# Kernel optimization log

Measured on AMD Instinct MI355X. Metric: run time of the kernel, lower is better.

The kernel has to match this reference:

```python
import math
import jax
import jax.numpy as jnp
from jax import lax

D_MODEL = 1024
BATCH = 32
SEQ = 2048
DEPTH = 2
DEC_BATCH = 16
DEC_SEQ = 64
PAST_LEN = 1024

CHUNK = 64
N_MIXERS = 2
N_ATTN_LAYERS = (DEPTH + 1) // 2
N_SSM_LAYERS = DEPTH // 2
N_HEADS = 16
N_KV_HEADS = 4
HEAD_DIM = D_MODEL // N_HEADS
Q_PER_KV = N_HEADS // N_KV_HEADS
QKV_DIM = (N_HEADS + 2 * N_KV_HEADS) * HEAD_DIM
ROT_DIM = HEAD_DIM // 4
ROPE_THETA = 500000.0
WINDOW = 128
BAND_CHUNKS = WINDOW // CHUNK
GROUP_SIZE = 16
N_GROUPS = D_MODEL // GROUP_SIZE
STATE_DIM = 64
D_FF = 2816
CONV_WIDTH = 3
NORM_EPS = 1e-6
NEG_INF = -1e30


def rms_norm(x, g):
    x32 = x.astype(jnp.float32)
    y = x32 * lax.rsqrt(jnp.mean(x32 * x32, axis=-1, keepdims=True) + NORM_EPS) * g.astype(jnp.float32)
    return y.astype(x.dtype)


def partial_rope(x, pos):
    half = ROT_DIM // 2
    inv_freq = jnp.power(jnp.float32(ROPE_THETA), -jnp.arange(half, dtype=jnp.float32) * (2.0 / ROT_DIM))
    ang = pos.astype(jnp.float32)[:, None] * inv_freq[None, :]
    cos = jnp.cos(ang)[None, :, None, :]
    sin = jnp.sin(ang)[None, :, None, :]
    xf = x.astype(jnp.float32)
    x1 = xf[..., :half]
    x2 = xf[..., half:ROT_DIM]
    out = jnp.concatenate([x1 * cos - x2 * sin, x2 * cos + x1 * sin, xf[..., ROT_DIM:]], axis=-1)
    return out.astype(x.dtype)


def qkv_project(h, w_qkv, b_qkv, pos):
    b, t, _ = h.shape
    qkv = h @ w_qkv + b_qkv
    nq = N_HEADS * HEAD_DIM
    nk = N_KV_HEADS * HEAD_DIM
    q = qkv[..., :nq].reshape(b, t, N_HEADS, HEAD_DIM)
    k = qkv[..., nq:nq + nk].reshape(b, t, N_KV_HEADS, HEAD_DIM)
    v = qkv[..., nq + nk:].reshape(b, t, N_KV_HEADS, HEAD_DIM)
    return partial_rope(q, pos), partial_rope(k, pos), v


def sink_softmax(s, sink, mask=None):
    if mask is not None:
        s = jnp.where(mask, s, NEG_INF)
    m = jnp.maximum(jnp.max(s, axis=-1, keepdims=True), sink)
    p = jnp.exp(s - m)
    return p / (jnp.sum(p, axis=-1, keepdims=True) + jnp.exp(sink - m))


def attn_prompt(h, w_qkv, b_qkv, sinks, w_o, b_o):
    b, s_len, _ = h.shape
    n_c = s_len // CHUNK
    q, k, v = qkv_project(h, w_qkv, b_qkv, jnp.arange(s_len))
    qb = q.reshape(b, n_c, CHUNK, N_KV_HEADS, Q_PER_KV, HEAD_DIM)
    pad = ((0, 0), (BAND_CHUNKS * CHUNK, 0), (0, 0), (0, 0))
    kp = jnp.pad(k, pad).reshape(b, n_c + BAND_CHUNKS, CHUNK, N_KV_HEADS, HEAD_DIM)
    vp = jnp.pad(v, pad).reshape(b, n_c + BAND_CHUNKS, CHUNK, N_KV_HEADS, HEAD_DIM)
    kb = jnp.concatenate([kp[:, j:j + n_c] for j in range(BAND_CHUNKS + 1)], axis=2)
    vb = jnp.concatenate([vp[:, j:j + n_c] for j in range(BAND_CHUNKS + 1)], axis=2)
    sc = jnp.einsum('bnqhgd,bnkhd->bnhgqk', qb, kb).astype(jnp.float32) * (HEAD_DIM ** -0.5)
    key_pos = (jnp.arange(n_c)[:, None] - BAND_CHUNKS) * CHUNK + jnp.arange((BAND_CHUNKS + 1) * CHUNK)[None, :]
    mask = (key_pos >= 0)[None, :, None, None, None, :]
    sink = sinks.astype(jnp.float32).reshape(N_KV_HEADS, Q_PER_KV)[None, None, :, :, None, None]
    p = sink_softmax(sc, sink, mask)
    o = jnp.einsum('bnhgqk,bnkhd->bnqhgd', p.astype(vb.dtype), vb).reshape(b, s_len, D_MODEL)
    return o @ w_o + b_o, k[:, -WINDOW:], v[:, -WINDOW:]


def attn_sample(h, ck, cv, w_qkv, b_qkv, sinks, w_o, b_o):
    b, t, _ = h.shape
    q, k, v = qkv_project(h, w_qkv, b_qkv, PAST_LEN + jnp.arange(t))
    kk = jnp.concatenate([ck.astype(k.dtype), k], axis=1)
    vv = jnp.concatenate([cv.astype(v.dtype), v], axis=1)
    qg = q.reshape(b, t, N_KV_HEADS, Q_PER_KV, HEAD_DIM)
    sc = jnp.einsum('bqhgd,bkhd->bhgqk', qg, kk).astype(jnp.float32) * (HEAD_DIM ** -0.5)
    sink = sinks.astype(jnp.float32).reshape(N_KV_HEADS, Q_PER_KV)[None, :, :, None, None]
    p = sink_softmax(sc, sink)
    o = jnp.einsum('bhgqk,bkhd->bqhgd', p.astype(vv.dtype), vv).reshape(b, t, D_MODEL)
    w_rows = ck.shape[1]
    return o @ w_o + b_o, kk[:, -w_rows:], vv[:, -w_rows:]


def _affine_combine(e1, e2):
    ar1, ai1, br1, bi1 = e1
    ar2, ai2, br2, bi2 = e2
    return (ar2 * ar1 - ai2 * ai1,
            ar2 * ai1 + ai2 * ar1,
            ar2 * br1 - ai2 * bi1 + br2,
            ar2 * bi1 + ai2 * br1 + bi2)


def s5_discretize(lam_re, lam_im, log_dt, b_re, b_im):
    lr = lam_re.astype(jnp.float32)
    li = lam_im.astype(jnp.float32)
    dt = jnp.exp(log_dt.astype(jnp.float32))[:, None]
    mag = jnp.exp(lr * dt)
    lbar_re = mag * jnp.cos(li * dt)
    lbar_im = mag * jnp.sin(li * dt)
    nr = lbar_re - 1.0
    ni = lbar_im
    den = lr * lr + li * li
    cr = (nr * lr + ni * li) / den
    ci = (ni * lr - nr * li) / den
    br = b_re.astype(jnp.float32)
    bi = b_im.astype(jnp.float32)
    bbar_re = cr[..., None] * br - ci[..., None] * bi
    bbar_im = cr[..., None] * bi + ci[..., None] * br
    return lbar_re, lbar_im, bbar_re, bbar_im


def s5_mixer(h, h0_re, h0_im, lam_re, lam_im, log_dt, b_re, b_im, c_re, c_im, d_skip, w_glu, b_glu):
    b, t, _ = h.shape
    blk = min(t, CHUNK)
    n_blk = t // blk
    u = h.astype(jnp.float32).reshape(b, n_blk, blk, N_GROUPS, GROUP_SIZE).transpose(1, 0, 2, 3, 4)
    lr, li, bbr, bbi = s5_discretize(lam_re, lam_im, log_dt, b_re, b_im)
    cr = c_re.astype(jnp.float32)
    ci = c_im.astype(jnp.float32)

    def block(carry, u_blk):
        hr, hi = carry
        xr = jnp.einsum('blgi,gpi->blgp', u_blk, bbr)
        xi = jnp.einsum('blgi,gpi->blgp', u_blk, bbi)
        xr = xr.at[:, 0].add(lr * hr - li * hi)
        xi = xi.at[:, 0].add(lr * hi + li * hr)
        ar = jnp.broadcast_to(lr, xr.shape)
        ai = jnp.broadcast_to(li, xi.shape)
        _, _, sr, si = lax.associative_scan(_affine_combine, (ar, ai, xr, xi), axis=1)
        y = jnp.einsum('blgp,gip->blgi', sr, cr) - jnp.einsum('blgp,gip->blgi', si, ci)
        return (sr[:, -1], si[:, -1]), y

    (hr, hi), ys = lax.scan(block, (h0_re.astype(jnp.float32), h0_im.astype(jnp.float32)), u)
    y = ys.transpose(1, 0, 2, 3, 4).reshape(b, t, D_MODEL) + d_skip.astype(jnp.float32) * h.astype(jnp.float32)
    z = jax.nn.gelu(y).astype(h.dtype)
    ag = z @ w_glu + b_glu
    out = ag[..., :D_MODEL] * jax.nn.sigmoid(ag[..., D_MODEL:])
    return out, hr, hi


def conv_ffn(h, prev, w_up, conv_w, conv_b, w_down):
    t = h.shape[1]
    up = h @ w_up
    full = jnp.concatenate([prev.astype(up.dtype), up], axis=1)
    c = conv_b
    for j in range(CONV_WIDTH):
        c = c + conv_w[j] * full[:, j:j + t]
    y = (jax.nn.gelu(c[..., :D_FF]) * c[..., D_FF:]) @ w_down
    return y, full[:, -(CONV_WIDTH - 1):]


def setup_inputs(seed: int = 0) -> dict:
    key = jax.random.key(seed)
    ks = iter(jax.random.split(key, 40))
    f32 = jnp.float32

    def nrm(shape, scale=1.0):
        return jax.random.normal(next(ks), shape, f32) * scale

    na, ns = N_ATTN_LAYERS, N_SSM_LAYERS
    win_rows = min(WINDOW, PAST_LEN)
    lam_im = jnp.pi * jnp.arange(STATE_DIM, dtype=f32)[None, None, :] + nrm((ns, N_GROUPS, STATE_DIM), 0.01)
    return {
        'x_prompt': nrm((BATCH, SEQ, D_MODEL)),
        'x_sample': nrm((DEC_BATCH, DEC_SEQ, D_MODEL)),
        'cache_k': nrm((na, DEC_BATCH, win_rows, N_KV_HEADS, HEAD_DIM)),
        'cache_v': nrm((na, DEC_BATCH, win_rows, N_KV_HEADS, HEAD_DIM)),
        'state_ssm_re': nrm((ns, DEC_BATCH, N_GROUPS, STATE_DIM), 0.5),
        'state_ssm_im': nrm((ns, DEC_BATCH, N_GROUPS, STATE_DIM), 0.5),
        'cache_conv': nrm((DEPTH, DEC_BATCH, CONV_WIDTH - 1, 2 * D_FF)),
        'g_pre_mix': 1.0 + nrm((DEPTH, D_MODEL), 0.05),
        'g_post_mix': 1.0 + nrm((DEPTH, D_MODEL), 0.05),
        'g_pre_ffn': 1.0 + nrm((DEPTH, D_MODEL), 0.05),
        'g_post_ffn': 1.0 + nrm((DEPTH, D_MODEL), 0.05),
        'w_qkv': nrm((na, D_MODEL, QKV_DIM), D_MODEL ** -0.5),
        'b_qkv': nrm((na, QKV_DIM), 0.02),
        'attn_sinks': nrm((na, N_HEADS), 0.5),
        'w_o': nrm((na, D_MODEL, D_MODEL), D_MODEL ** -0.5),
        'b_o': nrm((na, D_MODEL), 0.02),
        'ssm_lam_re': -0.5 + nrm((ns, N_GROUPS, STATE_DIM), 0.01),
        'ssm_lam_im': lam_im,
        'ssm_log_dt': jax.random.uniform(next(ks), (ns, N_GROUPS), f32, math.log(1e-3), math.log(1e-1)),
        'ssm_b_re': nrm((ns, N_GROUPS, STATE_DIM, GROUP_SIZE), (2 * GROUP_SIZE) ** -0.5),
        'ssm_b_im': nrm((ns, N_GROUPS, STATE_DIM, GROUP_SIZE), (2 * GROUP_SIZE) ** -0.5),
        'ssm_c_re': nrm((ns, N_GROUPS, GROUP_SIZE, STATE_DIM), (2 * STATE_DIM) ** -0.5),
        'ssm_c_im': nrm((ns, N_GROUPS, GROUP_SIZE, STATE_DIM), (2 * STATE_DIM) ** -0.5),
        'ssm_d': nrm((ns, D_MODEL)),
        'w_glu': nrm((ns, D_MODEL, 2 * D_MODEL), D_MODEL ** -0.5),
        'b_glu': nrm((ns, 2 * D_MODEL), 0.02),
        'w_up': nrm((DEPTH, D_MODEL, 2 * D_FF), D_MODEL ** -0.5),
        'conv_w': nrm((DEPTH, CONV_WIDTH, 2 * D_FF), CONV_WIDTH ** -0.5),
        'conv_b': nrm((DEPTH, 2 * D_FF), 0.02),
        'w_down': nrm((DEPTH, D_FF, D_MODEL), D_FF ** -0.5),
    }


def reference(x_prompt, x_sample, cache_k, cache_v, state_ssm_re, state_ssm_im, cache_conv,
              g_pre_mix, g_post_mix, g_pre_ffn, g_post_ffn,
              w_qkv, b_qkv, attn_sinks, w_o, b_o,
              ssm_lam_re, ssm_lam_im, ssm_log_dt, ssm_b_re, ssm_b_im, ssm_c_re, ssm_c_im, ssm_d, w_glu, b_glu,
              w_up, conv_w, conv_b, w_down):
    xp, xs = x_prompt, x_sample
    bp = xp.shape[0]
    k_p, v_p, k_s, v_s = [], [], [], []
    re_p, im_p, re_s, im_s = [], [], [], []
    conv_p, conv_s = [], []
    for i in range(DEPTH):
        j = i // N_MIXERS
        hp = rms_norm(xp, g_pre_mix[i])
        hs = rms_norm(xs, g_pre_mix[i])
        if i % N_MIXERS == 0:
            mp, kpi, vpi = attn_prompt(hp, w_qkv[j], b_qkv[j], attn_sinks[j], w_o[j], b_o[j])
            ms, ksi, vsi = attn_sample(hs, cache_k[j], cache_v[j], w_qkv[j], b_qkv[j], attn_sinks[j], w_o[j], b_o[j])
            k_p.append(kpi)
            v_p.append(vpi)
            k_s.append(ksi)
            v_s.append(vsi)
        else:
            ssm_params = (ssm_lam_re[j], ssm_lam_im[j], ssm_log_dt[j], ssm_b_re[j], ssm_b_im[j],
                          ssm_c_re[j], ssm_c_im[j], ssm_d[j], w_glu[j], b_glu[j])
            h0 = jnp.zeros((bp, N_GROUPS, STATE_DIM), jnp.float32)
            mp, hrp, hip = s5_mixer(hp, h0, h0, *ssm_params)
            ms, hrs, his = s5_mixer(hs, state_ssm_re[j], state_ssm_im[j], *ssm_params)
            re_p.append(hrp)
            im_p.append(hip)
            re_s.append(hrs)
# ... rest of the reference not shown
```

## Files before the change

### kernel.hip

```cpp
#include <hip/hip_runtime.h>
#include <hip/hip_cooperative_groups.h>
#include <cstdio>
#include <cstdint>
namespace cg = cooperative_groups;

#define LAS __attribute__((address_space(3)))
typedef unsigned short bf16_t;
typedef short bf16x8 __attribute__((ext_vector_type(8)));
typedef short s16x4 __attribute__((ext_vector_type(4)));
typedef float f32x4 __attribute__((ext_vector_type(4)));
typedef float f32x16 __attribute__((ext_vector_type(16)));
typedef unsigned u32x4 __attribute__((ext_vector_type(4)));
typedef unsigned u32x2 __attribute__((ext_vector_type(2)));

constexpr int DM = 1024, NB = 32, SEQ = 2048, MP = NB * SEQ, DB = 16, DS = 64, MS = DB * DS, MT = MP + MS;
constexpr int QKVD = 1536, FF = 2816, FF2 = 5632, NSEG = MT / 64;
constexpr int KVROWS = MP + DB * 192;
constexpr float EPS = 1e-6f, LOG2E = 1.4426950408889634f, QSCALE = 0.125f * 1.4426950408889634f;
constexpr size_t O_Y = 0, O_KP = (size_t)MT * DM, O_VP = O_KP + (size_t)NB * 128 * 256, O_KS = O_VP + (size_t)NB * 128 * 256, O_VS = O_KS + (size_t)DB * 128 * 256,
                 O_REP = O_VS + (size_t)DB * 128 * 256, O_IMP = O_REP + NB * 4096, O_RES = O_IMP + NB * 4096, O_IMS = O_RES + DB * 4096,
                 O_CP = O_IMS + DB * 4096, O_CS = O_CP + (size_t)2 * NB * 2 * FF2, O_END = O_CS + (size_t)2 * DB * 2 * FF2;
constexpr size_t MiB = 1u << 20;
constexpr size_t WS_WQKV = 1 * MiB, WS_WO = 4 * MiB, WS_WGLU = 6 * MiB, WS_WUP = 10 * MiB, WS_WDN = 32 * MiB, WS_ROPE = 43 * MiB, WS_SS = 44 * MiB,
                 WS_A = 54 * MiB, WS_MB = 185 * MiB, WS_E = 316 * MiB, WS_G = 406 * MiB, WS_Q = WS_G, WS_K = WS_G + 132 * MiB, WS_V = WS_K + 34 * MiB, WS_X16 = WS_G + 358 * MiB, WS_SACC = WS_X16 + 131 * MiB, WS_END = WS_SACC + 44 * MiB;
// ... 343 lines not shown
#pragma unroll 8
    for (int i = 0; i < 32; ++i) { const int kk = 2 * i + (lane >> 5); scr[kk * 33 + (lane & 31)] = W[(size_t)(k0 + kk) * N + n0 + (lane & 31)]; }
    asm volatile("s_waitcnt lgkmcnt(0)" ::: "memory");
    int r0 = n0;
    if (pair_half > 0) { const int half = n0 / pair_half, c = n0 % pair_half; r0 = 256 * (c / 128) + 128 * half + (c % 128); }
    const int c = lane & 7;
#pragma unroll
    for (int j = 0; j < 4; ++j) { const int n = (lane >> 3) + 8 * j; const LAS float* s = scr + (8 * c) * 33 + n;
        u32x4 o; o.x = pk2(s[0 * 33], s[1 * 33]); o.y = pk2(s[2 * 33], s[3 * 33]); o.z = pk2(s[4 * 33], s[5 * 33]); o.w = pk2(s[6 * 33], s[7 * 33]);
        *(u32x4*)(WT + (size_t)(r0 + n) * K + k0 + 8 * c) = o; }
    asm volatile("s_waitcnt lgkmcnt(0)" ::: "memory");
}

template <bool HAS_M, bool HAS_NEXT, bool XIN_F32, bool XOUT_F32, bool M_F32 = false>
__device__ __forceinline__ void row_pass(const void* xin, void* xout, const bf16_t* mrow, const float* ssrow, int nslots, const float* gpost, const float* gnext, bf16_t* arow, int lane, const float* saccrow = nullptr, const float* mbias = nullptr) {
    f32x4 v[4];
#pragma unroll
    for (int j = 0; j < 4; ++j) {
        if constexpr (XIN_F32) v[j] = *((const f32x4*)xin + lane + 64 * j);
        else { const u32x2 xw = *((const u32x2*)xin + lane + 64 * j); v[j][0] = __uint_as_float(xw.x << 16); v[j][1] = __uint_as_float(xw.x & 0xffff0000u); v[j][2] = __uint_as_float(xw.y << 16); v[j][3] = __uint_as_float(xw.y & 0xffff0000u); }
    }
    if constexpr (HAS_M) {
        f32x4 mv[4]; float s;
        if constexpr (M_F32) {
            s = 0.f;
#pragma unroll
            for (int j = 0; j < 4; ++j) { mv[j] = mbias ? *((const f32x4*)mbias + lane + 64 * j) : (f32x4){0.f, 0.f, 0.f, 0.f};
                for (int sl = 0; sl < nslots; ++sl) mv[j] += *((const f32x4*)(saccrow + (size_t)sl * MS * DM) + lane + 64 * j);
                s += (mv[j][0] * mv[j][0] + mv[j][1] * mv[j][1]) + (mv[j][2] * mv[j][2] + mv[j][3] * mv[j][3]); }
        } else {
            s = (lane < nslots) ? ssrow[lane] : 0.f;
#pragma unroll
            for (int j = 0; j < 4; ++j) { const u32x2 mw = *((const u32x2*)mrow + lane + 64 * j);
                mv[j][0] = __uint_as_float(mw.x << 16); mv[j][1] = __uint_as_float(mw.x & 0xffff0000u); mv[j][2] = __uint_as_float(mw.y << 16); mv[j][3] = __uint_as_float(mw.y & 0xffff0000u); }
        }
        s = wave_sum(s);
        const float rstd = 1.0f / sqrtf(s * (1.0f / DM) + EPS);
#pragma unroll
        for (int j = 0; j < 4; ++j) {
            const f32x4 gp = *((const f32x4*)gpost + lane + 64 * j);
            v[j] += mv[j] * rstd * gp;
            if constexpr (XOUT_F32) *((f32x4*)xout + lane + 64 * j) = v[j];
            else { u32x2 w; w.x = cvt_pk_bf16(v[j][0], v[j][1]); w.y = cvt_pk_bf16(v[j][2], v[j][3]); *((u32x2*)xout + lane + 64 * j) = w; }
        }
    }
    if constexpr (HAS_NEXT) {
        float s2 = 0.f;
#pragma unroll
        for (int j = 0; j < 4; ++j) s2 += (v[j][0] * v[j][0] + v[j][1] * v[j][1]) + (v[j][2] * v[j][2] + v[j][3] * v[j][3]);
        s2 = wave_sum(s2);
        const float rstd2 = 1.0f / sqrtf(s2 * (1.0f / DM) + EPS);
#pragma unroll
        for (int j = 0; j < 4; ++j) { const f32x4 gn = *((const f32x4*)gnext + lane + 64 * j);
            u32x2 w; w.x = cvt_pk_bf16(v[j][0] * rstd2 * gn[0], v[j][1] * rstd2 * gn[1]); w.y = cvt_pk_bf16(v[j][2] * rstd2 * gn[2], v[j][3] * rstd2 * gn[3]);
            *((u32x2*)arow + lane + 64 * j) = w; }
    }
}

__device__ __forceinline__ s16x4 vtr(LAS const unsigned char* p) { return __builtin_bit_cast(s16x4, __builtin_amdgcn_ds_read_tr16_b64_v4i16((LAS s16x4*)p)); }
__device__ __forceinline__ void attn_unit_coords(int u, int& qrow0, int& krow0, int& kb0, int& kvh) {
    if (u < NB * 128) { const int b = u >> 7, rem = u & 127, c = rem >> 2; kvh = rem & 3; qrow0 = b * SEQ + c * 64; krow0 = qrow0 - 128; kb0 = c >= 2 ? 0 : 2 * (2 - c); }
    else { const int u2 = u - NB * 128, b = u2 >> 2; kvh = u2 & 3; qrow0 = MP + b * 64; krow0 = MP + b * 192; kb0 = 0; }
}
__device__ __forceinline__ void attn_phase(LAS unsigned char* lds, const bf16_t* Qb, const bf16_t* Kb, const bf16_t* Vb, bf16_t* Ob, const float* sinks, int G, int blk) {
    const int tid = threadIdx.x, lane = tid & 63, w = __builtin_amdgcn_readfirstlane(tid >> 6), r32 = lane & 31, hi = lane >> 5;
    constexpr int KST = 144, VST = 192, KOFF = 0, VOFF = 192 * KST, OOFF = VOFF + 192 * VST, OST = 136;
    constexpr int NUNITS = NB * 32 * 4 + DB * 4;
    LAS unsigned char* ostage = lds + OOFF + w * (32 * OST);
    u32x4 kreg[3], vreg[3]; bf16x8 qnext[4];
    int qrow0 = 0, krow0 = 0, kb0 = 0, kvh = 0;
#define ATTN_LOAD(UU) do { int q0_, k0_, b0_, h0_; attn_unit_coords((UU), q0_, k0_, b0_, h0_); \
        _Pragma("unroll") for (int i = 0; i < 3; ++i) { const int p_ = tid + 512 * i, row_ = p_ >> 3, ch_ = p_ & 7; \
            if (row_ >= b0_ * 32) { const size_t go_ = (size_t)(k0_ + row_) * 256 + h0_ * 64 + ch_ * 8; kreg[i] = *(const u32x4*)(Kb + go_); vreg[i] = *(const u32x4*)(Vb + go_); } } \
        { const size_t qr_ = (size_t)q0_ + (w & 1) * 32 + r32; const int hq_ = h0_ * 4 + (w >> 1); \
          _Pragma("unroll") for (int dk = 0; dk < 4; ++dk) qnext[dk] = *(const bf16x8*)(Qb + qr_ * DM + hq_ * 64 + dk * 16 + hi * 8); } } while (0)
    if (blk < NUNITS) ATTN_LOAD(blk);
    for (int u = blk; u < NUNITS; u += G) {
        attn_unit_coords(u, qrow0, krow0, kb0, kvh);
        __syncthreads();
#pragma unroll
        for (int i = 0; i < 3; ++i) { const int p = tid + 512 * i, row = p >> 3, ch = p & 7;
            if (row >= kb0 * 32) { *(LAS u32x4*)(lds + KOFF + row * KST + ch * 16) = kreg[i]; *(LAS u32x4*)(lds + VOFF + row * VST + ch * 16) = vreg[i]; } }
        bf16x8 qf[4];
#pragma unroll
        for (int dk = 0; dk < 4; ++dk) qf[dk] = qnext[dk];
        const int hq = kvh * 4 + (w >> 1); const size_t qrowb = (size_t)qrow0 + (w & 1) * 32;
        __syncthreads();
        if (u + G < NUNITS) ATTN_LOAD(u + G);
        f32x16 sc[6];
        float mx = -3.0e38f;
#pragma unroll
        for (int kb = 0; kb < 6; ++kb) {
            if (kb >= kb0) {
                f32x16 a = {};
#pragma unroll
                for (int dk = 0; dk < 4; ++dk) { const bf16x8 kf = *(const LAS bf16x8*)(lds + KOFF + (32 * kb + r32) * KST + (dk * 16 + hi * 8) * 2); a = __builtin_amdgcn_mfma_f32_32x32x16_bf16(kf, qf[dk], a, 0, 0, 0); }
#pragma unroll
                for (int r = 0; r < 16; ++r) mx = fmaxf(mx, a[r]);
                sc[kb] = a;
            }
        }
        mx = fmaxf(mx, __shfl_xor(mx, 32));
        const float sinkl = sinks[hq] * LOG2E; mx = fmaxf(mx, sinkl);
        float ls = 0.f;
#pragma unroll
        for (int kb = 0; kb < 6; ++kb) {
            if (kb >= kb0) {
#pragma unroll
                for (int r = 0; r < 16; ++r) { const float p = __builtin_amdgcn_exp2f(sc[kb][r] - mx); sc[kb][r] = p; ls += p; }
            }
        }
        ls += __shfl_xor(ls, 32);
        const float inv = 1.0f / (ls + __builtin_amdgcn_exp2f(sinkl - mx));
        f32x16 o[2]; o[0] = f32x16{}; o[1] = f32x16{};
        const int vlane = VOFF + (4 * hi + ((lane >> 2) & 3)) * VST + (16 * ((lane >> 4) & 1) + 4 * (lane & 3)) * 2;
#pragma unroll
        for (int kb = 0; kb < 6; ++kb) {
            if (kb >= kb0) {
#pragma unroll
                for (int s = 0; s < 2; ++s) {
                    u32x4 pw; pw.x = cvt_pk_bf16(sc[kb][8 * s + 0], sc[kb][8 * s + 1]); pw.y = cvt_pk_bf16(sc[kb][8 * s + 2], sc[kb][8 * s + 3]); pw.z = cvt_pk_bf16(sc[kb][8 * s + 4], sc[kb][8 * s + 5]); pw.w = cvt_pk_bf16(sc[kb][8 * s + 6], sc[kb][8 * s + 7]);
                    const bf16x8 pf = __builtin_bit_cast(bf16x8, pw);
#pragma unroll
                    for (int db = 0; db < 2; ++db) {
                        LAS const unsigned char* vp = lds + vlane + (32 * kb + 16 * s) * VST + db * 64;
                        const s16x4 lo = vtr(vp), h4 = vtr(vp + 8 * VST);
                        const bf16x8 vf = (bf16x8){lo[0], lo[1], lo[2], lo[3], h4[0], h4[1], h4[2], h4[3]};
                        o[db] = __builtin_amdgcn_mfma_f32_32x32x16_bf16(vf, pf, o[db], 0, 0, 0);
                    }
                }
            }
        }
#pragma unroll
        for (int db = 0; db < 2; ++db)
#pragma unroll
            for (int rq = 0; rq < 4; ++rq) {
                u32x2 wv; wv.x = cvt_pk_bf16(o[db][4 * rq] * inv, o[db][4 * rq + 1] * inv); wv.y = cvt_pk_bf16(o[db][4 * rq + 2] * inv, o[db][4 * rq + 3] * inv);
                *(LAS u32x2*)(ostage + r32 * OST + (32 * db + 8 * rq + 4 * hi) * 2) = wv;
            }
        asm volatile("s_waitcnt lgkmcnt(0)" ::: "memory");
#pragma unroll
        for (int i = 0; i < 4; ++i) { const int row = i * 8 + (lane >> 3), ch = lane & 7;
            const u32x2 a = *(const LAS u32x2*)(ostage + row * OST + ch * 16), b = *(const LAS u32x2*)(ostage + row * OST + ch * 16 + 8);
            u32x4 v; v.x = a.x; v.y = a.y; v.z = b.x; v.w = b.y;
            *(u32x4*)(Ob + (qrowb + row) * DM + hq * 64 + ch * 8) = v; }
        asm volatile("s_waitcnt lgkmcnt(0)" ::: "memory");
    }
#undef ATTN_LOAD
}

struct SsmP { const float *lam_re, *lam_im, *log_dt, *b_re, *b_im, *c_re, *c_im, *dsk, *st_re, *st_im; float *o_rep, *o_imp, *o_res, *o_ims; };
__device__ __forceinline__ void ssm_phase(LAS unsigned char* lds, const bf16_t* A3, bf16_t* Z, const SsmP P, int G, int blk) {
    const int tid = threadIdx.x, lane = tid & 63, w = __builtin_amdgcn_readfirstlane(tid >> 6), p = lane & 31, hi = lane >> 5;
    constexpr int IST = 72;
    LAS unsigned char* img = lds + w * (128 * IST);
    const bool samp = (w >= 4);
    const int nunits = samp ? (DB / 2) * 64 : (NB / 2) * 64, T = samp ? DS : SEQ;
    for (int uu = blk * 4 + (w & 3); uu < nunits; uu += G * 4) {
        const int bp = uu >> 6, g = uu & 63;
        const int rowbase0 = samp ? MP + (2 * bp) * DS : (2 * bp) * SEQ, bstride = T;
        const float dt = expf(P.log_dt[g]);
        float lbr[2], lbi[2], zr[2], zi[2], hr[2], hm[2];
#pragma unroll
        for (int pp = 0; pp < 2; ++pp) {
            const int ps = g * 64 + p + 32 * pp; const float lr = P.lam_re[ps], li = P.lam_im[ps];
            const float mag = expf(lr * dt); lbr[pp] = mag * cosf(li * dt); lbi[pp] = mag * sinf(li * dt);
            const float nr = lbr[pp] - 1.0f, ni = lbi[pp], den = lr * lr + li * li;
            zr[pp] = (nr * lr + ni * li) / den; zi[pp] = (ni * lr - nr * li) / den;
            if (samp) { const int so = ((2 * bp + hi) * 64 + g) * 64 + p + 32 * pp; hr[pp] = P.st_re[so]; hm[pp] = P.st_im[so]; } else { hr[pp] = 0.f; hm[pp] = 0.f; }
        }
        bf16x8 bfrag[4];
#pragma unroll
        for (int pp = 0; pp < 2; ++pp) {
            const float* br = P.b_re + ((size_t)(g * 64 + p + 32 * pp)) * 16 + 8 * hi; const float* bi = P.b_im + ((size_t)(g * 64 + p + 32 * pp)) * 16 + 8 * hi;
            const f32x4 br0 = *(const f32x4*)br, br1 = *(const f32x4*)(br + 4), bi0 = *(const f32x4*)bi, bi1 = *(const f32x4*)(bi + 4);
            u32x4 wre, wim;
            wre.x = cvt_pk_bf16(zr[pp] * br0[0] - zi[pp] * bi0[0], zr[pp] * br0[1] - zi[pp] * bi0[1]); wre.y = cvt_pk_bf16(zr[pp] * br0[2] - zi[pp] * bi0[2], zr[pp] * br0[3] - zi[pp] * bi0[3]);
            wre.z = cvt_pk_bf16(zr[pp] * br1[0] - zi[pp] * bi1[0], zr[pp] * br1[1] - zi[pp] * bi1[1]); wre.w = cvt_pk_bf16(zr[pp] * br1[2] - zi[pp] * bi1[2], zr[pp] * br1[3] - zi[pp] * bi1[3]);
            wim.x = cvt_pk_bf16(zr[pp] * bi0[0] + zi[pp] * br0[0], zr[pp] * bi0[1] + zi[pp] * br0[1]); wim.y = cvt_pk_bf16(zr[pp] * bi0[2] + zi[pp] * br0[2], zr[pp] * bi0[3] + zi[pp] * br0[3]);
            wim.z = cvt_pk_bf16(zr[pp] * bi1[0] + zi[pp] * br1[0], zr[pp] * bi1[1] + zi[pp] * br1[1]); wim.w = cvt_pk_bf16(zr[pp] * bi1[2] + zi[pp] * br1[2], zr[pp] * bi1[3] + zi[pp] * br1[3]);
            bfrag[pp] = __builtin_bit_cast(bf16x8, wre); bfrag[2 + pp] = __builtin_bit_cast(bf16x8, wim);
        }
        const int ci = lane & 15, kg = lane >> 4;
        bf16x8 cfrag[4];
#pragma unroll
        for (int kb = 0; kb < 4; ++kb) {
            const float* cp = ((kb < 2) ? P.c_re : P.c_im) + ((size_t)(g * 16 + ci)) * 64 + 32 * (kb & 1) + 8 * kg; const float sg = (kb < 2) ? 1.f : -1.f;
            const f32x4 c0 = *(const f32x4*)cp, c1 = *(const f32x4*)(cp + 4);
            u32x4 wc_; wc_.x = cvt_pk_bf16(sg * c0[0], sg * c0[1]); wc_.y = cvt_pk_bf16(sg * c0[2], sg * c0[3]); wc_.z = cvt_pk_bf16(sg * c1[0], sg * c1[1]); wc_.w = cvt_pk_bf16(sg * c1[2], sg * c1[3]);
            cfrag[kb] = __builtin_bit_cast(bf16x8, wc_);
        }
        const f32x4 dsk4 = *(const f32x4*)(P.dsk + g * 16 + 4 * kg);
        const int hip = (p >> 2) & 1, jp = (p & 3) + 4 * (p >> 3);
        const bf16_t* uptr = A3 + ((size_t)(rowbase0 + hip * bstride + jp)) * DM + g * 16 + 8 * hi;
        const size_t yoff = ((size_t)(rowbase0 + ci)) * DM + g * 16 + 4 * kg; const size_t boff = (size_t)bstride * DM;
        const int nblk = T / 16;
        bf16x8 ufA = *(const bf16x8*)uptr, ufB = *(const bf16x8*)(uptr + (size_t)16 * DM), ufC = *(const bf16x8*)(uptr + (size_t)32 * DM);
        u32x2 unA0 = *(const u32x2*)(A3 + yoff), unA1 = *(const u32x2*)(A3 + yoff + boff);
        u32x2 unB0 = *(const u32x2*)(A3 + yoff + (size_t)16 * DM), unB1 = *(const u32x2*)(A3 + yoff + boff + (size_t)16 * DM);
        u32x2 unC0 = *(const u32x2*)(A3 + yoff + (size_t)32 * DM), unC1 = *(const u32x2*)(A3 + yoff + boff + (size_t)32 * DM);
        for (int tb = 0; tb < nblk; ++tb) {
            const bf16x8 ucur = ufA; const u32x2 uc0 = unA0, uc1 = unA1;
            ufA = ufB; unA0 = unB0; unA1 = unB1; ufB = ufC; unB0 = unC0; unB1 = unC1;
            if (tb + 3 < nblk) { ufC = *(const bf16x8*)(uptr + (size_t)(tb + 3) * 16 * DM); unC0 = *(const u32x2*)(A3 + yoff + (size_t)(tb + 3) * 16 * DM); unC1 = *(const u32x2*)(A3 + yoff + boff + (size_t)(tb + 3) * 16 * DM); }
            f32x16 X[4];
#pragma unroll
            for (int cb = 0; cb < 4; ++cb) { f32x16 z = {}; X[cb] = __builtin_amdgcn_mfma_f32_32x32x16_bf16(ucur, bfrag[cb], z, 0, 0, 0); }
#pragma unroll
            for (int r = 0; r < 16; ++r) {
#pragma unroll
                for (int pp = 0; pp < 2; ++pp) {
                    const float nr = lbr[pp] * hr[pp] - lbi[pp] * hm[pp] + X[pp][r];
                    const float ni = lbr[pp] * hm[pp] + lbi[pp] * hr[pp] + X[2 + pp][r];
                    hr[pp] = nr; hm[pp] = ni; X[pp][r] = nr; X[2 + pp][r] = ni;
                }
            }
#pragma unroll
            for (int cb = 0; cb < 4; ++cb)
#pragma unroll
                for (int q = 0; q < 4; ++q) {
                    u32x2 wv; wv.x = cvt_pk_bf16(X[cb][4 * q], X[cb][4 * q + 1]); wv.y = cvt_pk_bf16(X[cb][4 * q + 2], X[cb][4 * q + 3]);
                    *(LAS u32x2*)(img + (cb * 32 + p) * IST + (16 * hi + 4 * q) * 2) = wv;
                }
            asm volatile("s_waitcnt lgkmcnt(0)" ::: "memory");
#pragma unroll
            for (int rb = 0; rb < 2; ++rb) {
                f32x4 y = {0.f, 0.f, 0.f, 0.f};
#pragma unroll
                for (int kb = 0; kb < 4; ++kb) {
                    LAS const unsigned char* ap = img + (32 * kb + 8 * kg + (ci >> 2)) * IST + (16 * rb + 4 * (ci & 3)) * 2;
                    const s16x4 lo = vtr(ap), h4 = vtr(ap + 4 * IST);
                    const bf16x8 af = (bf16x8){lo[0], lo[1], lo[2], lo[3], h4[0], h4[1], h4[2], h4[3]};
                    y = __builtin_amdgcn_mfma_f32_16x16x32_bf16(cfrag[kb], af, y, 0, 0, 0);
                }
                const u32x2 uw = rb ? uc1 : uc0;
                const float z0 = gelu_tanh(y[0] + dsk4[0] * __uint_as_float(uw.x << 16)), z1 = gelu_tanh(y[1] + dsk4[1] * __uint_as_float(uw.x & 0xffff0000u));
                const float z2 = gelu_tanh(y[2] + dsk4[2] * __uint_as_float(uw.y << 16)), z3 = gelu_tanh(y[3] + dsk4[3] * __uint_as_float(uw.y & 0xffff0000u));
                u32x2 zw; zw.x = cvt_pk_bf16(z0, z1); zw.y = cvt_pk_bf16(z2, z3);
                *(u32x2*)(Z + yoff + (rb ? boff : 0) + (size_t)tb * 16 * DM) = zw;
            }
            asm volatile("" ::: "memory");
        }
#pragma unroll
        for (int pp = 0; pp < 2; ++pp) {
            const int so = ((2 * bp + hi) * 64 + g) * 64 + p + 32 * pp;
            if (samp) { P.o_res[so] = hr[pp]; P.o_ims[so] = hm[pp]; } else { P.o_rep[so] = hr[pp]; P.o_imp[so] = hm[pp]; }
        }
    }
}


#define XB_TMO      128
#define XB_XCNT(j)  (256  + 64 * (j))
#define XB_XSUB(j)  (1280 + 64 * (j))
#define XB_XGEN(j)  (2304 + 64 * (j))
#define XB_TOP      3328
#define XB_TOPGEN   3392
#define XCD_BAR_WORDS 3456
#define XB_SPIN_CAP (1u << 18)
__device__ __forceinline__ unsigned xb_ld(unsigned* p)              { return __hip_atomic_load(p, __ATOMIC_RELAXED, __HIP_MEMORY_SCOPE_AGENT); }
__device__ __forceinline__ unsigned xb_add(unsigned* p, unsigned v) { return __hip_atomic_fetch_add(p, v, __ATOMIC_RELAXED, __HIP_MEMORY_SCOPE_AGENT); }
__device__ __forceinline__ unsigned xb_xcc_id() { return (unsigned)__builtin_amdgcn_s_getreg((3 << 11) | 20) & 0xFu; }
#define XB_SPIN(cond, bar) do { unsigned _sp = 0; while (cond) { __builtin_amdgcn_s_sleep(1); \
    if ((++_sp & 255u) == 0u) { if (xb_ld(&(bar)[XB_TMO])) break; if (_sp > XB_SPIN_CAP) { atomicAdd(&(bar)[XB_TMO], 1u); break; } } } } while (0)
struct XcdBarrier { unsigned* bar; unsigned x; volatile LAS unsigned* st; };
__device__ __forceinline__ XcdBarrier xcd_barrier_post(unsigned* bar, volatile LAS unsigned* st) {
    XcdBarrier b; b.bar = bar; b.x = xb_xcc_id(); b.st = st;
    if (threadIdx.x == 0) (void)xb_add(&bar[XB_XCNT(b.x)], 1u);
    return b;
}
__device__ __forceinline__ void xcd_barrier_complete(unsigned* bar, unsigned x, unsigned& nloc, unsigned& nx) {
    const unsigned G = gridDim.x * gridDim.y * gridDim.z;
    unsigned sum, cnt, mine, sp = 0u;
    for (;;) {
        sum = 0u; cnt = 0u; mine = 0u;
#pragma unroll
        for (unsigned j = 0; j < 16; ++j) { const unsigned c = xb_ld(&bar[XB_XCNT(j)]); sum += c; cnt += (c > 0u) ? 1u : 0u; mine = (j == x) ? c : mine; }
        if (sum == G) break;
        __builtin_amdgcn_s_sleep(1);
        if ((++sp & 255u) == 0u) { if (xb_ld(&bar[XB_TMO])) break; if (sp > XB_SPIN_CAP) { atomicAdd(&bar[XB_TMO], 1u); break; } }
    }
    nloc = mine > 0u ? mine : 1u; nx = cnt > 0u ? cnt : 1u;
}
__device__ __forceinline__ void xcd_barrier(const XcdBarrier& b) {
    asm volatile("s_waitcnt vmcnt(0)" ::: "memory");
    __syncthreads();
    if (threadIdx.x == 0) {
        unsigned* bar = b.bar;
        __builtin_amdgcn_s_waitcnt(0);
        unsigned nloc = b.st[0], nx = b.st[1];
        if (nloc == 0u) { xcd_barrier_complete(bar, b.x, nloc, nx); b.st[0] = nloc; b.st[1] = nx; }
        const unsigned old = xb_add(&bar[XB_XSUB(b.x)], 1u);
        const unsigned gen = old / nloc;
        if (old + 1u == (gen + 1u) * nloc) {
            __builtin_amdgcn_fence(__ATOMIC_RELEASE, "agent");
            asm volatile("s_waitcnt vmcnt(0)" ::: "memory");
            const unsigned og = xb_add(&bar[XB_TOP], 1u);
            const unsigned tg = og / nx;
            if (og + 1u == (tg + 1u) * nx) xb_add(&bar[XB_TOPGEN], 1u);
            else XB_SPIN(xb_ld(&bar[XB_TOPGEN]) == tg, bar);
            __builtin_amdgcn_fence(__ATOMIC_ACQUIRE, "agent");
            xb_add(&bar[XB_XGEN(b.x)], 1u);
            asm volatile("s_waitcnt vmcnt(0)" ::: "memory");
        } else {
            XB_SPIN(xb_ld(&bar[XB_XGEN(b.x)]) == gen, bar);
            __builtin_amdgcn_fence(__ATOMIC_ACQUIRE, "agent");
            asm volatile("s_waitcnt vmcnt(0)" ::: "memory");
        }
    }
    __syncthreads();
}

__device__ __forceinline__ void phase_prologue(LAS unsigned char* lds, const Args& args, unsigned char* ws, float* out, int G, int blk, int wave, int lane, int tid) {
    const int gw = blk * 8 + wave, NGW = G * 8;
    bf16_t* Wqkv = (bf16_t*)(ws + WS_WQKV); bf16_t* Wo = (bf16_t*)(ws + WS_WO); bf16_t* Wglu = (bf16_t*)(ws + WS_WGLU); bf16_t* Wup = (bf16_t*)(ws + WS_WUP); bf16_t* Wdn = (bf16_t*)(ws + WS_WDN);
    float* rope = (float*)(ws + WS_ROPE); bf16_t* Abuf = (bf16_t*)(ws + WS_A); bf16_t* Kbuf = (bf16_t*)(ws + WS_K); bf16_t* Vbuf = (bf16_t*)(ws + WS_V);
    LAS float* scr = (LAS float*)(lds + wave * 16384);
    constexpr int I_QKV = 16 * 48, I_O = 16 * 32, I_GLU = 16 * 64, I_UP = 16 * 176, I_DN = 44 * 32;
    constexpr int NITEMS = I_QKV + I_O + I_GLU + 2 * I_UP + 2 * I_DN;
    for (int it = gw; it < NITEMS; it += NGW) {
        int r = it;
        if (r < I_QKV) { transpose_item(args.in[11], DM, QKVD, Wqkv, 0, scr, r, lane); continue; } r -= I_QKV;
        if (r < I_O) { transpose_item(args.in[14], DM, DM, Wo, 0, scr, r, lane); continue; } r -= I_O;
        if (r < I_GLU) { transpose_item(args.in[24], DM, 2 * DM, Wglu, DM, scr, r, lane); continue; } r -= I_GLU;
        if (r < 2 * I_UP) { const int l = r / I_UP; transpose_item(args.in[26] + (size_t)l * DM * FF2, DM, FF2, Wup + (size_t)l * FF2 * DM, FF, scr, r % I_UP, lane); continue; } r -= 2 * I_UP;
        { const int l = r / I_DN; transpose_item(args.in[29] + (size_t)l * FF * DM, FF, DM, Wdn + (size_t)l * DM * FF, 0, scr, r % I_DN, lane); }
    }
    for (int i = blk * 512 + tid; i < SEQ * 8; i += G * 512) { const int pos = i >> 3, f = i & 7; const float inv_freq = powf(500000.0f, -(float)f * 0.125f); const float ang = (float)pos * inv_freq;
        rope[pos * 16 + f] = cosf(ang); rope[pos * 16 + 8 + f] = sinf(ang); }
    for (int i = blk * 512 + tid; i < DB * 128 * 64; i += G * 512) {
        const int b = i / (128 * 64), rem = i % (128 * 64), row = rem >> 6, c4 = (rem & 63) * 4;
        const f32x4 kv = *(const f32x4*)(args.in[2] + ((size_t)(b * 128 + row)) * 256 + c4), vv = *(const f32x4*)(args.in[3] + ((size_t)(b * 128 + row)) * 256 + c4);
        u32x2 kw, vw; kw.x = cvt_pk_bf16(kv[0], kv[1]); kw.y = cvt_pk_bf16(kv[2], kv[3]); vw.x = cvt_pk_bf16(vv[0], vv[1]); vw.y = cvt_pk_bf16(vv[2], vv[3]);
        const size_t krow = (size_t)MP + b * 192 + row;
        *(u32x2*)(Kbuf + krow * 256 + c4) = kw; *(u32x2*)(Vbuf + krow * 256 + c4) = vw;
        if (row >= 64) { *(f32x4*)(out + O_KS + ((size_t)(b * 128 + row - 64)) * 256 + c4) = kv; *(f32x4*)(out + O_VS + ((size_t)(b * 128 + row - 64)) * 256 + c4) = vv; }
    }
    {
        f32x4 gn[4], xa[4], xb_[4];
#pragma unroll
        for (int j = 0; j < 4; ++j) gn[j] = *((const f32x4*)args.in[7] + lane + 64 * j);
#define P0_X(mm) (((mm) < MP) ? args.in[0] + (size_t)(mm) * DM : args.in[1] + (size_t)((mm) - MP) * DM)
        int m = gw;
        if (m < MT) {
#pragma unroll
            for (int j = 0; j < 4; ++j) xa[j] = *((const f32x4*)P0_X(m) + lane + 64 * j);
        }
        for (; m < MT; m += NGW) {
            const int mn = m + NGW;
            if (mn < MT) {
#pragma unroll
                for (int j = 0; j < 4; ++j) xb_[j] = *((const f32x4*)P0_X(mn) + lane + 64 * j);
            }
            float s2 = 0.f;
#pragma unroll
            for (int j = 0; j < 4; ++j) s2 += (xa[j][0] * xa[j][0] + xa[j][1] * xa[j][1]) + (xa[j][2] * xa[j][2] + xa[j][3] * xa[j][3]);
            const float rstd2 = 1.0f / sqrtf(wave_sum(s2) * (1.0f / DM) + EPS);
#pragma unroll
            for (int j = 0; j < 4; ++j) { u32x2 w; w.x = cvt_pk_bf16(xa[j][0] * rstd2 * gn[j][0], xa[j][1] * rstd2 * gn[j][1]); w.y = cvt_pk_bf16(xa[j][2] * rstd2 * gn[j][2], xa[j][3] * rstd2 * gn[j][3]);
                *((u32x2*)(Abuf + (size_t)m * DM) + lane + 64 * j) = w; xa[j] = xb_[j]; }
        }
#undef P0_X
    }
}

template <bool XIN_F32>
__device__ __forceinline__ void rp_load(const void* xrow, const bf16_t* mrow, const float* ssrow, int nslots, int lane, f32x4 (&xf)[4], u32x2 (&xb)[4], u32x2 (&mw)[4], float& ssv) {
#pragma unroll
    for (int j = 0; j < 4; ++j) {
        if constexpr (XIN_F32) xf[j] = *((const f32x4*)xrow + lane + 64 * j); else xb[j] = *((const u32x2*)xrow + lane + 64 * j);
        mw[j] = *((const u32x2*)mrow + lane + 64 * j);
    }
    ssv = (lane < nslots) ? ssrow[lane] : 0.f;
}
template <int MODE>
__device__ __forceinline__ void rp_finish(const f32x4 (&xf)[4], const u32x2 (&xb)[4], const u32x2 (&mw)[4], float ssv, const f32x4 (&gp)[4], const f32x4 (&gn)[4], void* xout, bf16_t* arow, int lane) {
    f32x4 v[4];
    const float rstd = 1.0f / sqrtf(wave_sum(ssv) * (1.0f / DM) + EPS);
    float s2 = 0.f;
#pragma unroll
    for (int j = 0; j < 4; ++j) {
        if constexpr (MODE == 0) v[j] = xf[j];
        else { v[j][0] = __uint_as_float(xb[j].x << 16); v[j][1] = __uint_as_float(xb[j].x & 0xffff0000u); v[j][2] = __uint_as_float(xb[j].y << 16); v[j][3] = __uint_as_float(xb[j].y & 0xffff0000u); }
        f32x4 mv; mv[0] = __uint_as_float(mw[j].x << 16); mv[1] = __uint_as_float(mw[j].x & 0xffff0000u); mv[2] = __uint_as_float(mw[j].y << 16); mv[3] = __uint_as_float(mw[j].y & 0xffff0000u);
        v[j] += mv * rstd * gp[j];
        if constexpr (MODE == 2) *((f32x4*)xout + lane + 64 * j) = v[j];
        else { u32x2 w; w.x = cvt_pk_bf16(v[j][0], v[j][1]); w.y = cvt_pk_bf16(v[j][2], v[j][3]); *((u32x2*)xout + lane + 64 * j) = w; }
        s2 += (v[j][0] * v[j][0] + v[j][1] * v[j][1]) + (v[j][2] * v[j][2] + v[j][3] * v[j][3]);
    }
    if constexpr (MODE != 2) {
        const float rstd2 = 1.0f / sqrtf(wave_sum(s2) * (1.0f / DM) + EPS);
#pragma unroll
        for (int j = 0; j < 4; ++j) { u32x2 w; w.x = cvt_pk_bf16(v[j][0] * rstd2 * gn[j][0], v[j][1] * rstd2 * gn[j][1]); w.y = cvt_pk_bf16(v[j][2] * rstd2 * gn[j][2], v[j][3] * rstd2 * gn[j][3]);
            *((u32x2*)arow + lane + 64 * j) = w; }
    }
}
template <int MODE>
__device__ __forceinline__ void phase_rows(const float* x_prompt, const float* x_sample, bf16_t* X16, float* out, const bf16_t* Mbuf, const float* ss, int nslots, const float* gpost, const float* gnext, bf16_t* Abuf, int gw, int NGW, int lane, const float* sacc, const float* mbias, int ns) {
    int m = gw;
    {
        f32x4 gp[4], gn[4];
#pragma unroll
        for (int j = 0; j < 4; ++j) { gp[j] = *((const f32x4*)gpost + lane + 64 * j); gn[j] = (MODE != 2) ? *((const f32x4*)gnext + lane + 64 * j) : (f32x4){0.f, 0.f, 0.f, 0.f}; }
// ... 148 lines not shown
```

Baseline: 3.856 ms.

## Split SSM unit across wave pairs, each owning half the state dims

Result: no change. 3.834 ms (-0.6%).

```diff
diff --git a/kernel.hip b/kernel.hip
--- a/kernel.hip
+++ b/kernel.hip
@@ -519,103 +519,89 @@
 struct SsmP { const float *lam_re, *lam_im, *log_dt, *b_re, *b_im, *c_re, *c_im, *dsk, *st_re, *st_im; float *o_rep, *o_imp, *o_res, *o_ims; };
 __device__ __forceinline__ void ssm_phase(LAS unsigned char* lds, const bf16_t* A3, bf16_t* Z, const SsmP P, int G, int blk) {
     const int tid = threadIdx.x, lane = tid & 63, w = __builtin_amdgcn_readfirstlane(tid >> 6), p = lane & 31, hi = lane >> 5;
-    constexpr int IST = 72;
-    LAS unsigned char* img = lds + w * (128 * IST);
-    const bool samp = (w >= 4);
-    const int nunits = samp ? (DB / 2) * 64 : (NB / 2) * 64, T = samp ? DS : SEQ;
-    for (int uu = blk * 4 + (w & 3); uu < nunits; uu += G * 4) {
-        const int bp = uu >> 6, g = uu & 63;
-        const int rowbase0 = samp ? MP + (2 * bp) * DS : (2 * bp) * SEQ, bstride = T;
-        const float dt = expf(P.log_dt[g]);
-        float lbr[2], lbi[2], zr[2], zi[2], hr[2], hm[2];
-#pragma unroll
-        for (int pp = 0; pp < 2; ++pp) {
-            const int ps = g * 64 + p + 32 * pp; const float lr = P.lam_re[ps], li = P.lam_im[ps];
-            const float mag = expf(lr * dt); lbr[pp] = mag * cosf(li * dt); lbi[pp] = mag * sinf(li * dt);
-            const float nr = lbr[pp] - 1.0f, ni = lbi[pp], den = lr * lr + li * li;
-            zr[pp] = (nr * lr + ni * li) / den; zi[pp] = (ni * lr - nr * li) / den;
-            if (samp) { const int so = ((2 * bp + hi) * 64 + g) * 64 + p + 32 * pp; hr[pp] = P.st_re[so]; hm[pp] = P.st_im[so]; } else { hr[pp] = 0.f; hm[pp] = 0.f; }
-        }
-        bf16x8 bfrag[4];
-#pragma unroll
-        for (int pp = 0; pp < 2; ++pp) {
-            const float* br = P.b_re + ((size_t)(g * 64 + p + 32 * pp)) * 16 + 8 * hi; const float* bi = P.b_im + ((size_t)(g * 64 + p + 32 * pp)) * 16 + 8 * hi;
-            const f32x4 br0 = *(const f32x4*)br, br1 = *(const f32x4*)(br + 4), bi0 = *(const f32x4*)bi, bi1 = *(const f32x4*)(bi + 4);
-            u32x4 wre, wim;
-            wre.x = cvt_pk_bf16(zr[pp] * br0[0] - zi[pp] * bi0[0], zr[pp] * br0[1] - zi[pp] * bi0[1]); wre.y = cvt_pk_bf16(zr[pp] * br0[2] - zi[pp] * bi0[2], zr[pp] * br0[3] - zi[pp] * bi0[3]);
-            wre.z = cvt_pk_bf16(zr[pp] * br1[0] - zi[pp] * bi1[0], zr[pp] * br1[1] - zi[pp] * bi1[1]); wre.w = cvt_pk_bf16(zr[pp] * br1[2] - zi[pp] * bi1[2], zr[pp] * br1[3] - zi[pp] * bi1[3]);
-            wim.x = cvt_pk_bf16(zr[pp] * bi0[0] + zi[pp] * br0[0], zr[pp] * bi0[1] + zi[pp] * br0[1]); wim.y = cvt_pk_bf16(zr[pp] * bi0[2] + zi[pp] * br0[2], zr[pp] * bi0[3] + zi[pp] * br0[3]);
-            wim.z = cvt_pk_bf16(zr[pp] * bi1[0] + zi[pp] * br1[0], zr[pp] * bi1[1] + zi[pp] * br1[1]); wim.w = cvt_pk_bf16(zr[pp] * bi1[2] + zi[pp] * br1[2], zr[pp] * bi1[3] + zi[pp] * br1[3]);
-            bfrag[pp] = __builtin_bit_cast(bf16x8, wre); bfrag[2 + pp] = __builtin_bit_cast(bf16x8, wim);
-        }
-        const int ci = lane & 15, kg = lane >> 4;
-        bf16x8 cfrag[4];
-#pragma unroll
-        for (int kb = 0; kb < 4; ++kb) {
-            const float* cp = ((kb < 2) ? P.c_re : P.c_im) + ((size_t)(g * 16 + ci)) * 64 + 32 * (kb & 1) + 8 * kg; const float sg = (kb < 2) ? 1.f : -1.f;
-            const f32x4 c0 = *(const f32x4*)cp, c1 = *(const f32x4*)(cp + 4);
-            u32x4 wc_; wc_.x = cvt_pk_bf16(sg * c0[0], sg * c0[1]); wc_.y = cvt_pk_bf16(sg * c0[2], sg * c0[3]); wc_.z = cvt_pk_bf16(sg * c1[0], sg * c1[1]); wc_.w = cvt_pk_bf16(sg * c1[2], sg * c1[3]);
-            cfrag[kb] = __builtin_bit_cast(bf16x8, wc_);
-        }
-        const f32x4 dsk4 = *(const f32x4*)(P.dsk + g * 16 + 4 * kg);
-        const int hip = (p >> 2) & 1, jp = (p & 3) + 4 * (p >> 3);
-        const bf16_t* uptr = A3 + ((size_t)(rowbase0 + hip * bstride + jp)) * DM + g * 16 + 8 * hi;
-        const size_t yoff = ((size_t)(rowbase0 + ci)) * DM + g * 16 + 4 * kg; const size_t boff = (size_t)bstride * DM;
-        const int nblk = T / 16;
-        bf16x8 ufA = *(const bf16x8*)uptr, ufB = *(const bf16x8*)(uptr + (size_t)16 * DM), ufC = *(const bf16x8*)(uptr + (size_t)32 * DM);
-        u32x2 unA0 = *(const u32x2*)(A3 + yoff), unA1 = *(const u32x2*)(A3 + yoff + boff);
-        u32x2 unB0 = *(const u32x2*)(A3 + yoff + (size_t)16 * DM), unB1 = *(const u32x2*)(A3 + yoff + boff + (size_t)16 * DM);
-        u32x2 unC0 = *(const u32x2*)(A3 + yoff + (size_t)32 * DM), unC1 = *(const u32x2*)(A3 + yoff + boff + (size_t)32 * DM);
-        for (int tb = 0; tb < nblk; ++tb) {
-            const bf16x8 ucur = ufA; const u32x2 uc0 = unA0, uc1 = unA1;
-            ufA = ufB; unA0 = unB0; unA1 = unB1; ufB = ufC; unB0 = unC0; unB1 = unC1;
-            if (tb + 3 < nblk) { ufC = *(const bf16x8*)(uptr + (size_t)(tb + 3) * 16 * DM); unC0 = *(const u32x2*)(A3 + yoff + (size_t)(tb + 3) * 16 * DM); unC1 = *(const u32x2*)(A3 + yoff + boff + (size_t)(tb + 3) * 16 * DM); }
-            f32x16 X[4];
-#pragma unroll
-            for (int cb = 0; cb < 4; ++cb) { f32x16 z = {}; X[cb] = __builtin_amdgcn_mfma_f32_32x32x16_bf16(ucur, bfrag[cb], z, 0, 0, 0); }
-#pragma unroll
-            for (int r = 0; r < 16; ++r) {
-#pragma unroll
-                for (int pp = 0; pp < 2; ++pp) {
-                    const float nr = lbr[pp] * hr[pp] - lbi[pp] * hm[pp] + X[pp][r];
-                    const float ni = lbr[pp] * hm[pp] + lbi[pp] * hr[pp] + X[2 + pp][r];
-                    hr[pp] = nr; hm[pp] = ni; X[pp][r] = nr; X[2 + pp][r] = ni;
+    const int q = w >> 1, role = w & 1;
+    constexpr int IST = 72, IMG = 128 * IST;
+    LAS unsigned char* img0 = lds + q * (2 * IMG);
+    for (int pass = 0; pass < 2; ++pass) {
+        const bool samp = (pass == 0);
+        const int nunits = samp ? (DB / 2) * 64 : (NB / 2) * 64, T = samp ? DS : SEQ;
+        for (int uu = blk * 4 + q; uu < nunits; uu += G * 4) {
+            const int bp = uu >> 6, g = uu & 63;
+            const int rowbase0 = samp ? MP + (2 * bp) * DS : (2 * bp) * SEQ, bstride = T;
+            const float dt = expf(P.log_dt[g]);
+            const int ps = g * 64 + p + 32 * role; const float lr = P.lam_re[ps], li = P.lam_im[ps];
+            const float mag = expf(lr * dt); const float lbr = mag * cosf(li * dt), lbi = mag * sinf(li * dt);
+            const float nr0 = lbr - 1.0f, ni0 = lbi, den = lr * lr + li * li;
+            const float zr = (nr0 * lr + ni0 * li) / den, zi = (ni0 * lr - nr0 * li) / den;
+            float hr = 0.f, hm = 0.f;
+            const int so = ((2 * bp + hi) * 64 + g) * 64 + p + 32 * role;
+            if (samp) { hr = P.st_re[so]; hm = P.st_im[so]; }
+            bf16x8 bfre, bfim;
+            {
+                const float* br = P.b_re + ((size_t)ps) * 16 + 8 * hi; const float* bi = P.b_im + ((size_t)ps) * 16 + 8 * hi;
+                const f32x4 br0 = *(const f32x4*)br, br1 = *(const f32x4*)(br + 4), bi0 = *(const f32x4*)bi, bi1 = *(const f32x4*)(bi + 4);
+                u32x4 wre, wim;
+                wre.x = cvt_pk_bf16(zr * br0[0] - zi * bi0[0], zr * br0[1] - zi * bi0[1]); wre.y = cvt_pk_bf16(zr * br0[2] - zi * bi0[2], zr * br0[3] - zi * bi0[3]);
+                wre.z = cvt_pk_bf16(zr * br1[0] - zi * bi1[0], zr * br1[1] - zi * bi1[1]); wre.w = cvt_pk_bf16(zr * br1[2] - zi * bi1[2], zr * br1[3] - zi * bi1[3]);
+                wim.x = cvt_pk_bf16(zr * bi0[0] + zi * br0[0], zr * bi0[1] + zi * br0[1]); wim.y = cvt_pk_bf16(zr * bi0[2] + zi * br0[2], zr * bi0[3] + zi * br0[3]);
+                wim.z = cvt_pk_bf16(zr * bi1[0] + zi * br1[0], zr * bi1[1] + zi * br1[1]); wim.w = cvt_pk_bf16(zr * bi1[2] + zi * br1[2], zr * bi1[3] + zi * br1[3]);
+                bfre = __builtin_bit_cast(bf16x8, wre); bfim = __builtin_bit_cast(bf16x8, wim);
+            }
+            const int ci = lane & 15, kg = lane >> 4;
+            bf16x8 cfrag[4];
+#pragma unroll
+            for (int kb = 0; kb < 4; ++kb) {
+                const float* cp = ((kb < 2) ? P.c_re : P.c_im) + ((size_t)(g * 16 + ci)) * 64 + 32 * (kb & 1) + 8 * kg; const float sg = (kb < 2) ? 1.f : -1.f;
+                const f32x4 c0 = *(const f32x4*)cp, c1 = *(const f32x4*)(cp + 4);
+                u32x4 wc_; wc_.x = cvt_pk_bf16(sg * c0[0], sg * c0[1]); wc_.y = cvt_pk_bf16(sg * c0[2], sg * c0[3]); wc_.z = cvt_pk_bf16(sg * c1[0], sg * c1[1]); wc_.w = cvt_pk_bf16(sg * c1[2], sg * c1[3]);
+                cfrag[kb] = __builtin_bit_cast(bf16x8, wc_);
+            }
+            const f32x4 dsk4 = *(const f32x4*)(P.dsk + g * 16 + 4 * kg);
+            const int hip = (p >> 2) & 1, jp = (p & 3) + 4 * (p >> 3);
+            const bf16_t* uptr = A3 + ((size_t)(rowbase0 + hip * bstride + jp)) * DM + g * 16 + 8 * hi;
+            const size_t yoff = ((size_t)(rowbase0 + role * bstride + ci)) * DM + g * 16 + 4 * kg;
+            const int nblk = T / 16;
+            bf16x8 ufA = *(const bf16x8*)uptr, ufB = *(const bf16x8*)(uptr + (size_t)16 * DM), ufC = *(const bf16x8*)(uptr + (size_t)32 * DM);
+            u32x2 unA = *(const u32x2*)(A3 + yoff), unB = *(const u32x2*)(A3 + yoff + (size_t)16 * DM), unC = *(const u32x2*)(A3 + yoff + (size_t)32 * DM);
+            for (int tb = 0; tb < nblk; ++tb) {
+                LAS unsigned char* img = img0 + (tb & 1) * IMG;
+                const bf16x8 ucur = ufA; const u32x2 uw = unA;
+                ufA = ufB; unA = unB; ufB = ufC; unB = unC;
+                if (tb + 3 < nblk) { ufC = *(const bf16x8*)(uptr + (size_t)(tb + 3) * 16 * DM); unC = *(const u32x2*)(A3 + yoff + (size_t)(tb + 3) * 16 * DM); }
+                f32x16 Xr, Xi;
+                { f32x16 z = {}; Xr = __builtin_amdgcn_mfma_f32_32x32x16_bf16(ucur, bfre, z, 0, 0, 0); Xi = __builtin_amdgcn_mfma_f32_32x32x16_bf16(ucur, bfim, z, 0, 0, 0); }
+#pragma unroll
+                for (int r = 0; r < 16; ++r) {
+                    const float nr = lbr * hr - lbi * hm + Xr[r];
+                    const float ni = lbr * hm + lbi * hr + Xi[r];
+                    hr = nr; hm = ni; Xr[r] = nr; Xi[r] = ni;
                 }
-            }
-#pragma unroll
-            for (int cb = 0; cb < 4; ++cb)
-#pragma unroll
-                for (int q = 0; q < 4; ++q) {
-                    u32x2 wv; wv.x = cvt_pk_bf16(X[cb][4 * q], X[cb][4 * q + 1]); wv.y = cvt_pk_bf16(X[cb][4 * q + 2], X[cb][4 * q + 3]);
-                    *(LAS u32x2*)(img + (cb * 32 + p) * IST + (16 * hi + 4 * q) * 2) = wv;
+#pragma unroll
+                for (int q4 = 0; q4 < 4; ++q4) {
+                    u32x2 wr_, wi_; wr_.x = cvt_pk_bf16(Xr[4 * q4], Xr[4 * q4 + 1]); wr_.y = cvt_pk_bf16(Xr[4 * q4 + 2], Xr[4 * q4 + 3]); wi_.x = cvt_pk_bf16(Xi[4 * q4], Xi[4 * q4 + 1]); wi_.y = cvt_pk_bf16(Xi[4 * q4 + 2], Xi[4 * q4 + 3]);
+                    *(LAS u32x2*)(img + (role * 32 + p) * IST + (16 * hi + 4 * q4) * 2) = wr_;
+                    *(LAS u32x2*)(img + ((2 + role) * 32 + p) * IST + (16 * hi + 4 * q4) * 2) = wi_;
                 }
-            asm volatile("s_waitcnt lgkmcnt(0)" ::: "memory");
-#pragma unroll
-            for (int rb = 0; rb < 2; ++rb) {
+                asm volatile("s_waitcnt lgkmcnt(0)\n\ts_barrier" ::: "memory");
                 f32x4 y = {0.f, 0.f, 0.f, 0.f};
 #pragma unroll
                 for (int kb = 0; kb < 4; ++kb) {
-                    LAS const unsigned char* ap = img + (32 * kb + 8 * kg + (ci >> 2)) * IST + (16 * rb + 4 * (ci & 3)) * 2;
+                    LAS const unsigned char* ap = img + (32 * kb + 8 * kg + (ci >> 2)) * IST + (16 * role + 4 * (ci & 3)) * 2;
                     const s16x4 lo = vtr(ap), h4 = vtr(ap + 4 * IST);
                     const bf16x8 af = (bf16x8){lo[0], lo[1], lo[2], lo[3], h4[0], h4[1], h4[2], h4[3]};
                     y = __builtin_amdgcn_mfma_f32_16x16x32_bf16(cfrag[kb], af, y, 0, 0, 0);
                 }
-                const u32x2 uw = rb ? uc1 : uc0;
                 const float z0 = gelu_tanh(y[0] + dsk4[0] * __uint_as_float(uw.x << 16)), z1 = gelu_tanh(y[1] + dsk4[1] * __uint_as_float(uw.x & 0xffff0000u));
                 const float z2 = gelu_tanh(y[2] + dsk4[2] * __uint_as_float(uw.y << 16)), z3 = gelu_tanh(y[3] + dsk4[3] * __uint_as_float(uw.y & 0xffff0000u));
                 u32x2 zw; zw.x = cvt_pk_bf16(z0, z1); zw.y = cvt_pk_bf16(z2, z3);
-                *(u32x2*)(Z + yoff + (rb ? boff : 0) + (size_t)tb * 16 * DM) = zw;
-            }
-            asm volatile("" ::: "memory");
-        }
-#pragma unroll
-        for (int pp = 0; pp < 2; ++pp) {
-            const int so = ((2 * bp + hi) * 64 + g) * 64 + p + 32 * pp;
-            if (samp) { P.o_res[so] = hr[pp]; P.o_ims[so] = hm[pp]; } else { P.o_rep[so] = hr[pp]; P.o_imp[so] = hm[pp]; }
-        }
-    }
-}
-
+                *(u32x2*)(Z + yoff + (size_t)tb * 16 * DM) = zw;
+                asm volatile("s_waitcnt lgkmcnt(0)" ::: "memory");
+            }
+            if (samp) { P.o_res[so] = hr; P.o_ims[so] = hm; } else { P.o_rep[so] = hr; P.o_imp[so] = hm; }
+        }
+        __syncthreads();
+    }
+}
 
 #define XB_TMO      128
 #define XB_XCNT(j)  (256  + 64 * (j))
```
